# Kernel optimization log

Hardware: AMD Instinct MI355X
Metric: run time of the kernel (lower is better)

## Reference

```python
import jax
import jax.numpy as jnp
from jax import lax

D_MODEL = 1024
BATCH = 16
SEQ = 2048
DEPTH = 4

GRID_W = 64
CTX_LEN = 256
QBLK = 128
ROPE_THETA = 10000.0
EPS = 1e-6
NEG = -1e30
DH = 64
N_BRANCH = 4
BR_WIDTH = 8 * DH
H_A = 8
Q_LORA = 256
KV_LORA = 128
NOPE_A = 64
ROPE_A = 32
V_A = 64
H_B = 8
KV_B = 2
WINDOW = 128
H_C = 8
KH_MAX = 8
KW = 16
H_D = 8
KV_D = 2
D_FF = 256 * (-(-8 * D_MODEL // (3 * 256)))
MOD_CHUNKS = 6

IN_SPLITS = (
    ('a_cq', Q_LORA), ('a_ckv', KV_LORA), ('a_kr', ROPE_A),
    ('b_q', H_B * DH), ('b_k', KV_B * DH), ('b_v', KV_B * DH),
    ('c_q', H_C * DH), ('c_k', H_C * DH), ('c_v', H_C * DH),
    ('d_q', H_D * DH), ('d_k', KV_D * DH), ('d_v', KV_D * DH),
    ('gate', N_BRANCH * D_MODEL),
)
IN_COLS = sum(w for _, w in IN_SPLITS)


def rmsnorm(x, g):
    xf = x.astype(jnp.float32)
    y = xf * lax.rsqrt(jnp.mean(xf * xf, axis=-1, keepdims=True) + EPS)
    return (y * g.astype(jnp.float32)).astype(x.dtype)


def split_cols(p):
    out = {}
    off = 0
    for name, w in IN_SPLITS:
        out[name] = p[..., off:off + w]
        off += w
    return out


def heads(t, h):
    return t.reshape(t.shape[0], t.shape[1], h, t.shape[-1] // h)


def rope_1d(x, pos):
    d = x.shape[-1]
    inv = ROPE_THETA ** (-jnp.arange(d // 2, dtype=jnp.float32) * 2.0 / d)
    ang = pos.astype(jnp.float32)[:, None] * inv[None, :]
    cos = jnp.cos(ang)[:, None, :]
    sin = jnp.sin(ang)[:, None, :]
    xf = x.astype(jnp.float32)
    x1, x2 = xf[..., :d // 2], xf[..., d // 2:]
    return jnp.concatenate([x1 * cos - x2 * sin, x2 * cos + x1 * sin], axis=-1).astype(x.dtype)


def axial_rope(x, rows_pos, cols_pos):
    h = x.shape[-1] // 2
    return jnp.concatenate([rope_1d(x[..., :h], rows_pos), rope_1d(x[..., h:], cols_pos)], axis=-1)


def attend_dense(q, k, v, scale, sink=None):
    B, Tq, Hkv, G, dk = q.shape
    nb = Tq // QBLK
    qb = jnp.moveaxis(q.reshape(B, nb, QBLK, Hkv, G, dk), 1, 0)

    def block(qi):
        s = jnp.einsum('bqhgd,bkhd->bhgqk', qi, k, preferred_element_type=jnp.float32) * scale
        if sink is not None:
            sk = jnp.broadcast_to(sink.astype(jnp.float32)[None, :, :, None, None], s.shape[:-1] + (1,))
            p = jax.nn.softmax(jnp.concatenate([s, sk], axis=-1), axis=-1)[..., :-1]
        else:
            p = jax.nn.softmax(s, axis=-1)
        return jnp.einsum('bhgqk,bkhd->bqhgd', p.astype(v.dtype), v)

    o = lax.map(block, qb)
    return jnp.moveaxis(o, 0, 1).reshape(B, Tq, Hkv * G * v.shape[-1])


def attend_window(q, k, v, ck, cv, sink, scale):
    B, T, Hkv, G, d = q.shape
    L = ck.shape[1]
    nb = T // QBLK
    pad = ((0, 0), (QBLK, QBLK), (0, 0), (0, 0))

    def band(t):
        tp = jnp.pad(t, pad).reshape(B, nb + 2, QBLK, Hkv, t.shape[-1])
        tb = jnp.concatenate([tp[:, :-2], tp[:, 1:-1], tp[:, 2:]], axis=2)
        return jnp.moveaxis(tb, 1, 0)

    kb, vb = band(k), band(v)
    qb = jnp.moveaxis(q.reshape(B, nb, QBLK, Hkv, G, d), 1, 0)
    qi = jnp.arange(QBLK)[:, None] + QBLK
    kj = jnp.arange(3 * QBLK)[None, :]
    near = jnp.abs(qi - kj) <= WINDOW
    nloc = 3 * QBLK

    def block(args):
        n, qn, kn, vn = args
        kabs = n * QBLK - QBLK + kj
        valid = near & (kabs >= 0) & (kabs < T)
        s_loc = jnp.einsum('bqhgd,bkhd->bhgqk', qn, kn, preferred_element_type=jnp.float32) * scale
        s_loc = jnp.where(valid, s_loc, NEG)
        s_ctx = jnp.einsum('bqhgd,bkhd->bhgqk', qn, ck, preferred_element_type=jnp.float32) * scale
        s_snk = jnp.broadcast_to(sink.astype(jnp.float32)[None, :, :, None, None], s_loc.shape[:-1] + (1,))
        p = jax.nn.softmax(jnp.concatenate([s_loc, s_ctx, s_snk], axis=-1), axis=-1)
        p_loc = p[..., :nloc].astype(v.dtype)
        p_ctx = p[..., nloc:nloc + L].astype(v.dtype)
        return jnp.einsum('bhgqk,bkhd->bqhgd', p_loc, vn) + jnp.einsum('bhgqk,bkhd->bqhgd', p_ctx, cv)

    o = lax.map(block, (jnp.arange(nb), qb, kb, vb))
    return jnp.moveaxis(o, 0, 1).reshape(B, T, Hkv * G * d)


def attend_neighbourhood(q, k, v, ck, cv, rpb, scale):
    B, T, H, d = q.shape
    rows = T // GRID_W
    kh = min(KH_MAX, rows)
    nk = kh * GRID_W
    kg = k.reshape(B, rows, GRID_W, H, d)
    vg = v.reshape(B, rows, GRID_W, H, d)
    qg = jnp.moveaxis(q.reshape(B, rows, GRID_W, H, d), 1, 0)
    qc = jnp.arange(GRID_W)
    c0 = jnp.clip(qc - KW // 2, 0, GRID_W - KW)
    kc = jnp.arange(nk) % GRID_W
    kr_off = jnp.arange(nk) // GRID_W
    col_ok = (kc[None, :] >= c0[:, None]) & (kc[None, :] < c0[:, None] + KW)
    dc_idx = jnp.clip(kc[None, :] - qc[:, None], -(KW - 1), KW - 1) + (KW - 1)
    L = ck.shape[1]

    def row(args):
        r, qr = args
        r0 = jnp.clip(r - kh // 2, 0, rows - kh)
        kr = lax.dynamic_slice_in_dim(kg, r0, kh, axis=1).reshape(B, nk, H, d)
        vr = lax.dynamic_slice_in_dim(vg, r0, kh, axis=1).reshape(B, nk, H, d)
        dr_idx = jnp.clip(r0 + kr_off - r, -(KH_MAX - 1), KH_MAX - 1) + (KH_MAX - 1)
        bias = rpb[:, dr_idx[None, :], dc_idx].astype(jnp.float32)
        s_loc = jnp.einsum('bqhd,bkhd->bhqk', qr, kr, preferred_element_type=jnp.float32) * scale + bias
        s_loc = jnp.where(col_ok, s_loc, NEG)
        s_ctx = jnp.einsum('bqhd,bkhd->bhqk', qr, ck, preferred_element_type=jnp.float32) * scale
        p = jax.nn.softmax(jnp.concatenate([s_loc, s_ctx], axis=-1), axis=-1)
        p_loc = p[..., :nk].astype(v.dtype)
        p_ctx = p[..., nk:nk + L].astype(v.dtype)
        return jnp.einsum('bhqk,bkhd->bqhd', p_loc, vr) + jnp.einsum('bhqk,bkhd->bqhd', p_ctx, cv)

    o = lax.map(row, (jnp.arange(rows), qg))
    return jnp.moveaxis(o, 0, 1).reshape(B, T, H * d)


def gated_merge(gate_pre, branches, w_branch, w_out):
    o = jnp.stack(branches, axis=2)
    up = jnp.einsum('btnw,nwd->btnd', o, w_branch)
    g = jax.nn.sigmoid(gate_pre.reshape(up.shape))
    return jnp.sum(g * up, axis=2) @ w_out


def swiglu(u, w1, w2):
    a, b = jnp.split(u @ w1, 2, axis=-1)
    return (jax.nn.silu(a) * b) @ w2


def token_mixers(ux, uc, rows_pos, cols_pos, ctx_out, w_in, g_a_q, g_a_kv, w_a_uq, w_a_ukv,
                 sink_b, rpb_c, g_d_q, g_d_k, w_branch, w_out):
    B, T, _ = ux.shape
    L = uc.shape[1]
    px = split_cols(ux @ w_in)
    pc = split_cols(uc @ w_in)
    rope = lambda t: axial_rope(t, rows_pos, cols_pos)
    g_b = H_B // KV_B
    g_d = H_D // KV_D
    s_a = (NOPE_A + ROPE_A) ** -0.5
    s_h = DH ** -0.5

    def mla_q(p):
        return heads(rmsnorm(p['a_cq'], g_a_q) @ w_a_uq, H_A)

    def mla_kv(p, rotate):
        kv = heads(rmsnorm(p['a_ckv'], g_a_kv) @ w_a_ukv, H_A)
        kr = p['a_kr'][:, :, None, :]
        if rotate:
            kr = rope(kr)
        k = jnp.concatenate([kv[..., :NOPE_A], jnp.broadcast_to(kr, kv.shape[:-1] + (ROPE_A,))], axis=-1)
        return k, kv[..., NOPE_A:]

    qa = mla_q(px)
    qa = jnp.concatenate([qa[..., :NOPE_A], rope(qa[..., NOPE_A:])], axis=-1)
    ka, va = mla_kv(px, True)
    kca, vca = mla_kv(pc, False)
    oa = attend_dense(qa[:, :, :, None], jnp.concatenate([ka, kca], axis=1),
                      jnp.concatenate([va, vca], axis=1), s_a)

    qb = rope(heads(px['b_q'], H_B)).reshape(B, T, KV_B, g_b, DH)
    kb = rope(heads(px['b_k'], KV_B))
    vb = heads(px['b_v'], KV_B)
    kcb = heads(pc['b_k'], KV_B)
    vcb = heads(pc['b_v'], KV_B)
    sink = sink_b.reshape(KV_B, g_b)
    ob = attend_window(qb, kb, vb, kcb, vcb, sink, s_h)

    kcc = heads(pc['c_k'], H_C)
    vcc = heads(pc['c_v'], H_C)
    oc = attend_neighbourhood(heads(px['c_q'], H_C), heads(px['c_k'], H_C), heads(px['c_v'], H_C),
                              kcc, vcc, rpb_c, s_h)

    qd = rope(rmsnorm(heads(px['d_q'], H_D), g_d_q)).reshape(B, T, KV_D, g_d, DH)
    kd = rope(rmsnorm(heads(px['d_k'], KV_D), g_d_k))
    vd = heads(px['d_v'], KV_D)
    kcd = rmsnorm(heads(pc['d_k'], KV_D), g_d_k)
    vcd = heads(pc['d_v'], KV_D)
    od = attend_dense(qd, jnp.concatenate([kd, kcd], axis=1), jnp.concatenate([vd, vcd], axis=1), s_h)

    yx = gated_merge(px['gate'], (oa, ob, oc, od), w_branch, w_out)
    if not ctx_out:
        return yx, None

    oca = attend_dense(mla_q(pc)[:, :, :, None], kca, vca, s_a)
    ocb = attend_dense(heads(pc['b_q'], H_B).reshape(B, L, KV_B, g_b, DH), kcb, vcb, s_h, sink)
    occ = attend_dense(heads(pc['c_q'], H_C)[:, :, :, None], kcc, vcc, s_h)
    ocd = attend_dense(rmsnorm(heads(pc['d_q'], H_D), g_d_q).reshape(B, L, KV_D, g_d, DH), kcd, vcd, s_h)
    yc = gated_merge(pc['gate'], (oca, ocb, occ, ocd), w_branch, w_out)
    return yx, yc


def setup_inputs(seed: int = 0) -> dict:
    key = jax.random.key(seed)
    ks = jax.random.split(key, 23)
    f32 = jnp.float32

    def nrm(k, shape, std):
        return jax.random.normal(k, shape, f32) * std

    def gain(k, n):
        return 1.0 + 0.05 * jax.random.normal(k, (DEPTH, n), f32)

    L = DEPTH
    return {
        'x': nrm(ks[0], (BATCH, SEQ, D_MODEL), 1.0),
        'c': nrm(ks[1], (BATCH, D_MODEL), 1.0),
        'ctx': nrm(ks[2], (BATCH, CTX_LEN, D_MODEL), 1.0),
        'c_ctx': nrm(ks[3], (D_MODEL,), 1.0),
        'w_mod': nrm(ks[4], (L, D_MODEL, MOD_CHUNKS * D_MODEL), 0.5 * D_MODEL ** -0.5),
        'b_mod': nrm(ks[5], (L, MOD_CHUNKS * D_MODEL), 0.02),
        'g_pre_mix': gain(ks[6], D_MODEL),
        'g_post_mix': gain(ks[7], D_MODEL),
        'g_pre_ffn': gain(ks[8], D_MODEL),
        'g_post_ffn': gain(ks[9], D_MODEL),
        'w_in': nrm(ks[10], (L, D_MODEL, IN_COLS), D_MODEL ** -0.5),
        'g_a_q': gain(ks[11], Q_LORA),
        'g_a_kv': gain(ks[12], KV_LORA),
        'w_a_uq': nrm(ks[13], (L, Q_LORA, H_A * (NOPE_A + ROPE_A)), Q_LORA ** -0.5),
        'w_a_ukv': nrm(ks[14], (L, KV_LORA, H_A * (NOPE_A + V_A)), KV_LORA ** -0.5),
        'sink_b': nrm(ks[15], (L, H_B), 0.5),
        'rpb_c': nrm(ks[16], (L, H_C, 2 * KH_MAX - 1, 2 * KW - 1), 0.2),
        'g_d_q': gain(ks[17], DH),
        'g_d_k': gain(ks[18], DH),
        'w_branch': nrm(ks[19], (L, N_BRANCH, BR_WIDTH, D_MODEL), BR_WIDTH ** -0.5),
        'w_out': nrm(ks[20], (L, D_MODEL, D_MODEL), D_MODEL ** -0.5),
        'w_ffn_in': nrm(ks[21], (L, D_MODEL, 2 * D_FF), D_MODEL ** -0.5),
        'w_ffn_out': nrm(ks[22], (L, D_FF, D_MODEL), D_FF ** -0.5),
    }
# ... rest of the reference not shown
```

## Files before the change

### kernel.hip

```cpp
#include <hip/hip_runtime.h>
#include <hip/hip_cooperative_groups.h>
#include <cstdio>
#include <cstdint>
namespace cg = cooperative_groups;

typedef unsigned short bf16_t;
typedef short bf16x8 __attribute__((ext_vector_type(8)));
typedef short bf16x4 __attribute__((ext_vector_type(4)));
typedef float f32x4 __attribute__((ext_vector_type(4)));
typedef float f32x2 __attribute__((ext_vector_type(2)));
typedef unsigned u32x2 __attribute__((ext_vector_type(2)));
typedef unsigned u32x4 __attribute__((ext_vector_type(4)));
#define DEV __device__ __forceinline__

constexpr int DM = 1024, NBATCH = 16, SEQ = 2048, CTX = 256, DEPTH = 4;
constexpr int NCH = 2, BPC = NBATCH / NCH, LAT_C = BPC * SEQ, CTX_C = BPC * CTX, MC = LAT_C + CTX_C, MTOT = MC * NCH;
constexpr int INC = 7584, NPROJ = 3584, NWIN = 7680, PJLD = 2816, DFF = 2816, VTROWS = 1280;
#ifndef REP_G
#define REP_G 1
#endif
#ifndef REP_M
#define REP_M 1
#endif
#ifndef REP_A
#define REP_A 1
#endif
constexpr float LOG2E = 1.4426950408889634f;
constexpr int LST = 72;
constexpr int TILE_E = 128 * LST;
constexpr int SMEM_BYTES = 4 * TILE_E * 2 + 1024;

struct P {
    const float *x, *c, *ctx, *c_ctx, *w_mod, *b_mod, *g_pre_mix, *g_post_mix, *g_pre_ffn, *g_post_ffn, *w_in, *g_a_q, *g_a_kv,
        *w_a_uq, *w_a_ukv, *sink_b, *rpb_c, *g_d_q, *g_d_k, *w_branch, *w_out, *w_ffn_in, *w_ffn_out;
    float* out;
    bf16_t *WinT, *WuqT, *WukvT, *WbrT, *WoutT, *Wf1T, *Wf2T;
    float* mod; f32x2 *rt16, *rt8; float* hc;
    bf16_t *U, *YC, *PJ, *QA, *KN, *VT, *O, *MB, *ACT;
    unsigned char* G;
    unsigned* barw;
};

typedef __bf16 bf16v2 __attribute__((ext_vector_type(2)));
DEV unsigned pk_bf16(float lo, float hi) { bf16v2 v = __builtin_convertvector((f32x2){lo, hi}, bf16v2); return __builtin_bit_cast(unsigned, v); }
DEV float bf2f(unsigned short v) { return __uint_as_float(((unsigned)v) << 16); }
DEV void store4(bf16_t* p, f32x4 v) { u32x2 w; w.x = pk_bf16(v[0], v[1]); w.y = pk_bf16(v[2], v[3]); *(u32x2*)p = w; }
DEV float fexp2(float x) { return __builtin_amdgcn_exp2f(x); }
DEV float frcp(float x) { return __builtin_amdgcn_rcpf(x); }
DEV float wave_sum(float v) {
    v += __shfl_xor(v, 1); v += __shfl_xor(v, 2); v += __shfl_xor(v, 4); v += __shfl_xor(v, 8); v += __shfl_xor(v, 16); v += __shfl_xor(v, 32); return v;
}
DEV int ltid() { int t = threadIdx.x & 255; asm volatile("" : "+v"(t)); return t; }
DEV int uni(int v) { return __builtin_amdgcn_readfirstlane(v); }
DEV f32x4 mfma16(bf16x8 a, bf16x8 b, f32x4 c) { return __builtin_amdgcn_mfma_f32_16x16x32_bf16(a, b, c, 0, 0, 0); }

template <int NFT, bool SWAP>
DEV void gemm_mainloop(const bf16_t* __restrict__ A, int lda, const bf16_t* __restrict__ Bt, int ldb, int K, f32x4 (&acc)[NFT][4], bf16_t* sm) {
    const int tid = ltid(), lane = tid & 63, wid = uni(tid >> 6), wm = wid & 1, wn = wid >> 1, fr = lane & 15, fq = lane >> 4;
    bf16_t* sA = sm; bf16_t* sB = sm + 2 * TILE_E;
    const int lrow = tid >> 3, lc8 = (tid & 7) * 8;
    const bf16_t* ga = A + (size_t)lrow * lda + lc8;
    const bf16_t* gb = Bt + (size_t)lrow * ldb + lc8;
    u32x4 ra[4], rb[NFT];
#pragma unroll
    for (int ft = 0; ft < NFT; ++ft)
#pragma unroll
        for (int tt = 0; tt < 4; ++tt) acc[ft][tt] = (f32x4){0.f, 0.f, 0.f, 0.f};
#pragma unroll
    for (int i = 0; i < 4; ++i) ra[i] = *(const u32x4*)(ga + (size_t)(i * 32) * lda);
#pragma unroll
    for (int i = 0; i < NFT; ++i) rb[i] = *(const u32x4*)(gb + (size_t)(i * 32) * ldb);
#pragma unroll
    for (int i = 0; i < 4; ++i) *(u32x4*)(sA + (lrow + i * 32) * LST + lc8) = ra[i];
#pragma unroll
    for (int i = 0; i < NFT; ++i) *(u32x4*)(sB + (lrow + i * 32) * LST + lc8) = rb[i];
    const int nk = K >> 6;
    if (nk > 1) {
#pragma unroll
        for (int i = 0; i < 4; ++i) ra[i] = *(const u32x4*)(ga + (size_t)(i * 32) * lda + 64);
#pragma unroll
        for (int i = 0; i < NFT; ++i) rb[i] = *(const u32x4*)(gb + (size_t)(i * 32) * ldb + 64);
    }
    __syncthreads();
    for (int kt = 0; kt < nk; ++kt) {
        const int cur = kt & 1;
        if (kt + 1 < nk) {
            const int nx = cur ^ 1;
#pragma unroll
            for (int i = 0; i < 4; ++i) *(u32x4*)(sA + nx * TILE_E + (lrow + i * 32) * LST + lc8) = ra[i];
#pragma unroll
            for (int i = 0; i < NFT; ++i) *(u32x4*)(sB + nx * TILE_E + (lrow + i * 32) * LST + lc8) = rb[i];
        }
        if (kt + 2 < nk) {
            const int ko = (kt + 2) * 64;
#pragma unroll
            for (int i = 0; i < 4; ++i) ra[i] = *(const u32x4*)(ga + (size_t)(i * 32) * lda + ko);
#pragma unroll
            for (int i = 0; i < NFT; ++i) rb[i] = *(const u32x4*)(gb + (size_t)(i * 32) * ldb + ko);
        }
        __builtin_amdgcn_sched_barrier(0);
        const bf16_t* cA = sA + cur * TILE_E + (wm * 64 + fr) * LST + fq * 8;
        const bf16_t* cB = sB + cur * TILE_E + (wn * NFT * 16 + fr) * LST + fq * 8;
#pragma unroll
        for (int ks = 0; ks < 2; ++ks) {
            bf16x8 af[4], wf[NFT];
#pragma unroll
            for (int tt = 0; tt < 4; ++tt) af[tt] = *(const bf16x8*)(cA + tt * 16 * LST + ks * 32);
#pragma unroll
            for (int ft = 0; ft < NFT; ++ft) wf[ft] = *(const bf16x8*)(cB + ft * 16 * LST + ks * 32);
#pragma unroll
            for (int ft = 0; ft < NFT; ++ft)
#pragma unroll
                for (int tt = 0; tt < 4; ++tt) acc[ft][tt] = SWAP ? mfma16(af[tt], wf[ft], acc[ft][tt]) : mfma16(wf[ft], af[tt], acc[ft][tt]);
        }
        __syncthreads();
    }
}

DEV bool tile_xcd(int q, int x, int nM, int nN, int& m, int& n) {
    const int j = q >> 5, w = q & 31;
    const int pp = (((j >> 1) * 8 + x) << 1) + (j & 1);
    const int npn = nN >> 2;
    if (pp >= (nM >> 3) * npn) return false;
    const int pm = pp / npn, pn = pp - pm * npn;
    m = pm * 8 + (w & 7); n = pn * 4 + (w >> 3);
    return true;
}
#define TILE_LOOP(nM, nN) const int x_ = bid & 7, spx_ = G >> 3; int mt, nt; for (int q_ = bid >> 3; tile_xcd(q_, x_, nM, nN, mt, nt); q_ += spx_)

DEV int srccol(int mapid, int n) {
    switch (mapid) {
    case 0:
        if (n < 2816) { const int rho = n & 255; n = (n & ~255) + ((rho >> 5) & 3) * 64 + (rho >> 7) * 32 + (rho & 31); }
        if (n < 384) return n;
        if (n < 896) return n - 384 + 416;
        if (n < 1024) return n - 896 + 928;
// ... 322 lines not shown
        }
#pragma unroll
        for (int i = 0; i < 2; ++i) { const int id = tid + i * 256; const int dv = id >> 3, c = id & 7; *(u32x4*)(Vs + buf * VS_E + dv * 72 + c * 8) = rv[i]; }
    };

    f32x4 o[4][2]; float mrun[2], lsum[2];
#pragma unroll
    for (int q = 0; q < 2; ++q) { mrun[q] = -1e30f; lsum[q] = 0.f;
#pragma unroll
        for (int d = 0; d < 4; ++d) o[d][q] = (f32x4){0.f, 0.f, 0.f, 0.f}; }

    gload(0); lstore(0); gload(1); __syncthreads();
    for (int it = 0; it < ntf; ++it) {
        const int cur = it & 1;
        if (it + 1 < ntf) lstore(cur ^ 1);
        if (it + 2 < ntf) gload(it + 2);
        __builtin_amdgcn_sched_barrier(0);
        const int kt = ktlo + it - 4;
        bool active = it < nt;
        int r = 0, r0 = 0;
        if (MODE == 2 && !ctxq && it >= 4) { r = 2 * qt + (wid >> 1); r0 = min(max(r - 4, 0), 24); active = active && (kt >= r0 && kt < r0 + 8); }
        if (active) {
            f32x4 s[4][2];
            const bf16_t* kb = Ks + cur * KS_E + fr * KST + fq * 8;
            bf16x8 kf[4][NKS];
#pragma unroll
            for (int k4 = 0; k4 < 4; ++k4)
#pragma unroll
                for (int ks = 0; ks < NKS; ++ks) kf[k4][ks] = *(const bf16x8*)(kb + k4 * 16 * KST + ks * 32);
            __builtin_amdgcn_sched_barrier(0);
#pragma unroll
            for (int k4 = 0; k4 < 4; ++k4) {
#pragma unroll
                for (int q = 0; q < 2; ++q) s[k4][q] = (f32x4){0.f, 0.f, 0.f, 0.f};
#pragma unroll
                for (int ks = 0; ks < NKS; ++ks)
#pragma unroll
                    for (int q = 0; q < 2; ++q) s[k4][q] = mfma16(kf[k4][ks], qf[q][ks], s[k4][q]);
            }
            const bf16_t* vb = Vs + cur * VS_E + fr * 72 + fq * 4;
            bf16x8 vf[4][2];
#pragma unroll
            for (int d = 0; d < 4; ++d)
#pragma unroll
                for (int kb2 = 0; kb2 < 2; ++kb2) {
                    const u32x2 lo = *(const u32x2*)(vb + d * 16 * 72 + kb2 * 32), hi = *(const u32x2*)(vb + d * 16 * 72 + kb2 * 32 + 16);
                    u32x4 w; w.x = lo.x; w.y = lo.y; w.z = hi.x; w.w = hi.y;
                    vf[d][kb2] = __builtin_bit_cast(bf16x8, w);
                }
            __builtin_amdgcn_sched_barrier(0);
            if (!ctxq && it >= 4) {
                if (MODE == 1) {
#pragma unroll
                    for (int q = 0; q < 2; ++q) {
                        const int qpos = tok0 + q * 16 + fr;
#pragma unroll
                        for (int k4 = 0; k4 < 4; ++k4)
#pragma unroll
                            for (int j = 0; j < 4; ++j) { const int d = qpos - (kt * 64 + k4 * 16 + fq * 4 + j); if (d > 128 || d < -128) s[k4][q][j] = -1e30f; }
                    }
                }
                if (MODE == 2) {
#pragma unroll
                    for (int q = 0; q < 2; ++q) {
                        const int qc = (wid & 1) * 32 + q * 16 + fr; const int c0 = min(max(qc - 8, 0), 48);
                        const int bbase = (kt - r + 7) * 31 + 15 - qc;
#pragma unroll
                        for (int k4 = 0; k4 < 4; ++k4)
#pragma unroll
                            for (int j = 0; j < 4; ++j) {
                                const int kc = k4 * 16 + fq * 4 + j; const bool ok = (kc >= c0 && kc < c0 + 16);
                                const float bv = bias_s[ok ? bbase + kc : 0];
                                s[k4][q][j] = ok ? s[k4][q][j] + bv : -1e30f;
                            }
                    }
                }
            }
            bf16x8 pf[2][2];
#pragma unroll
            for (int q = 0; q < 2; ++q) {
                float mx = -1e30f;
#pragma unroll
                for (int k4 = 0; k4 < 4; ++k4) mx = fmaxf(mx, fmaxf(fmaxf(s[k4][q][0], s[k4][q][1]), fmaxf(s[k4][q][2], s[k4][q][3])));
                mx = fmaxf(mx, __shfl_xor(mx, 16)); mx = fmaxf(mx, __shfl_xor(mx, 32));
                const bool need = mx > mrun[q] + 8.f;
                if (__builtin_amdgcn_ballot_w64(need) != 0ull) {
                    const float mnew = need ? mx : mrun[q]; const float alpha = fexp2(mrun[q] - mnew); mrun[q] = mnew;
                    lsum[q] = lsum[q] * alpha;
#pragma unroll
                    for (int d = 0; d < 4; ++d) o[d][q] = o[d][q] * alpha;
                }
                const float mcur = mrun[q];
                float ps = 0.f;
#pragma unroll
                for (int k4 = 0; k4 < 4; ++k4)
#pragma unroll
                    for (int j = 0; j < 4; ++j) { const float e = fexp2(s[k4][q][j] - mcur); s[k4][q][j] = e; ps += e; }
                lsum[q] += ps;
#pragma unroll
                for (int kb2 = 0; kb2 < 2; ++kb2) {
                    u32x4 w; w.x = pk_bf16(s[2 * kb2][q][0], s[2 * kb2][q][1]); w.y = pk_bf16(s[2 * kb2][q][2], s[2 * kb2][q][3]);
                    w.z = pk_bf16(s[2 * kb2 + 1][q][0], s[2 * kb2 + 1][q][1]); w.w = pk_bf16(s[2 * kb2 + 1][q][2], s[2 * kb2 + 1][q][3]);
                    pf[q][kb2] = __builtin_bit_cast(bf16x8, w);
                }
            }
#pragma unroll
            for (int d = 0; d < 4; ++d)
#pragma unroll
                for (int kb2 = 0; kb2 < 2; ++kb2)
#pragma unroll
                    for (int q = 0; q < 2; ++q) o[d][q] = mfma16(vf[d][kb2], pf[q][kb2], o[d][q]);
        }
        __syncthreads();
    }
#pragma unroll
    for (int q = 0; q < 2; ++q) {
        float l = lsum[q]; l += __shfl_xor(l, 16); l += __shfl_xor(l, 32);
        if (MODE == 1) l += fexp2(p.sink_b[layer * 8 + head] * LOG2E - mrun[q]);
        const float inv = 1.f / l;
        bf16_t* dst = p.O + (size_t)(qrow0 + q * 16 + fr) * 2048 + MODE * 512 + head * 64 + fq * 4;
#pragma unroll
        for (int d = 0; d < 4; ++d) store4(dst + d * 16, o[d][q] * inv);
    }
}

DEV void merge_tile(const P& p, int ch, int mt, int nt, bf16_t* sm) {
    const int tid_ = ltid(), lane = tid_ & 63, wid = uni(tid_ >> 6), wm = wid & 1, wn = wid >> 1, fr = lane & 15, fq = lane >> 4;
    const int m0 = mt * 128, n0 = nt * 64;
    f32x4 tot[2][4];
#pragma unroll
    for (int ft = 0; ft < 2; ++ft)
#pragma unroll
        for (int tt = 0; tt < 4; ++tt) tot[ft][tt] = (f32x4){0.f, 0.f, 0.f, 0.f};
    for (int n = 0; n < 4; ++n) {
        f32x4 u[2][4];
        gemm_mainloop<2, false>(p.O + (size_t)m0 * 2048 + n * 512, 2048, p.WbrT + ((size_t)n * 1024 + n0) * 512, 512, 512, u, sm);
#pragma unroll
        for (int tt = 0; tt < 4; ++tt) {
            const unsigned char* gp = p.G + (size_t)(m0 + wm * 64 + tt * 16 + fr) * 4096 + n * 1024 + n0 + wn * 32 + fq * 4;
#pragma unroll
            for (int ft = 0; ft < 2; ++ft) {
                const unsigned w = *(const unsigned*)(gp + ft * 16);
                f32x4 g; g[0] = (float)(w & 255u); g[1] = (float)((w >> 8) & 255u); g[2] = (float)((w >> 16) & 255u); g[3] = (float)(w >> 24);
                tot[ft][tt] = tot[ft][tt] + (g * (1.f / 255.f)) * u[ft][tt];
            }
        }
    }
#pragma unroll
    for (int tt = 0; tt < 4; ++tt) {
        bf16_t* dst = p.MB + (size_t)(m0 + wm * 64 + tt * 16 + fr) * 1024 + n0 + wn * 32 + fq * 4;
        store4(dst, tot[0][tt]); store4(dst + 16, tot[1][tt]);
    }
}
DEV void store_tile_T(const f32x4 (&acc)[4][4], bf16_t* base, int ld, int row0, int col0) {
    const int tid_ = ltid(), lane = tid_ & 63, wid = uni(tid_ >> 6), wm = wid & 1, wn = wid >> 1, fr = lane & 15, fq = lane >> 4;
#pragma unroll
    for (int tt = 0; tt < 4; ++tt) {
        bf16_t* dst = base + (size_t)(row0 + wm * 64 + tt * 16 + fr) * ld + col0 + wn * 64 + fq * 4;
#pragma unroll
        for (int ft = 0; ft < 4; ++ft) store4(dst + ft * 16, acc[ft][tt]);
    }
}

namespace pg8 {
#define PG8_LAS __attribute__((address_space(3)))
constexpr int BM = 256, BK = 64, HALF = 128, HTB = HALF * BK * 2  , STAGE_BYTES = 8 * HTB, NXCD = 8, WGM = 8;

__host__ __device__ __forceinline__ int lds_byte(int r, int c) { const int st = (r >> 4) * 2 + (c >> 5), rr = r & 15, cc = c & 31, ob = rr * 64 + cc * 2; return st * 1024 + (ob ^ (((ob >> 9) & 1) << 5)); }
__host__ __device__ __forceinline__ void stage_rc(int b, int& R, int& C) { const int st = b / 1024, sb = b % 1024, swz = sb ^ (((sb >> 9) & 1) << 5); R = (st >> 1) * 16 + swz / 64; C = (st & 1) * 32 + (swz % 64) / 2; }
__host__ __device__ __forceinline__ int perm32(int rho) { const int n = rho >> 4, i = rho & 15; return 8 * (i >> 2) + 4 * n + (i & 3); }

struct Unit { int pm, pn; };
struct Gemm { const bf16_t* A; const bf16_t* Bt; int M, N, K; };

template <class Epi, class Sched, bool ALIGN_EPI = false, bool SP2 = false, bool SWAPMMA = false>
__device__ __forceinline__ void gemm_phase(PG8_LAS unsigned char* lds, const Gemm g, const Sched& S, const Epi& E) {
    const int tid = threadIdx.x, wid = __builtin_amdgcn_readfirstlane(tid >> 6), lane = tid & 63, wr = wid >> 2, wc = wid & 3, fr = lane & 15, fq = lane >> 4;
    const int K = g.K, nt = K / BK;
    unsigned voffA[2], voffB[2];
#pragma unroll
    for (int i = 0; i < 2; ++i) { int R, C; stage_rc(tid * 16 + i * 8192, R, C); const int Rb = Epi::PERM ? ((R & ~31) + perm32(R & 31)) : R;
        voffA[i] = (unsigned)(R * K + C) * 2u; voffB[i] = (unsigned)(Rb * K + C) * 2u; }
    const size_t kstep = (size_t)(BK * 2);
    const size_t hstep = (size_t)HALF * K * 2;
    const size_t tstep = 2 * hstep;
    const unsigned ldsw = (unsigned)wid * 1024u;
    const int aoff = lds_byte(wr * 64 + fr, fq * 8), boff = lds_byte(wc * 32 + fr, fq * 8);
#define PG8_SA(b, h) (((b) * 2 + (h)) * HTB)
#define PG8_SB(b, h) ((4 + (b) * 2 + (h)) * HTB)
#define PG8_STAGE(bufoff, gbase, voff) do { _Pragma("unroll") for (int _i = 0; _i < 2; ++_i) \
        __builtin_amdgcn_global_load_lds((const unsigned*)((const char*)(gbase) + (voff)[_i]), (PG8_LAS unsigned*)(lds + (bufoff) + ldsw + _i * 8192), 16, 0, 0); } while (0)
#define PG8_LDA(dst, b, h) do { _Pragma("unroll") for (int m = 0; m < 4; ++m) _Pragma("unroll") for (int k = 0; k < 2; ++k) dst[m][k] = *(const PG8_LAS bf16x8*)(lds + PG8_SA(b, h) + aoff + m * 2048 + k * 1024); } while (0)
#define PG8_LDB(dst, b, h) do { _Pragma("unroll") for (int n = 0; n < 2; ++n) _Pragma("unroll") for (int k = 0; k < 2; ++k) dst[n][k] = *(const PG8_LAS bf16x8*)(lds + PG8_SB(b, h) + boff + n * 2048 + k * 1024); } while (0)
#define PG8_MMA(ai, bj, At, Bt) do { __builtin_amdgcn_s_setprio(1); _Pragma("unroll") for (int m = 0; m < 4; ++m) _Pragma("unroll") for (int n = 0; n < 2; ++n) _Pragma("unroll") for (int k = 0; k < 2; ++k) \
        acc[ai][bj][m][n] = SWAPMMA ? __builtin_amdgcn_mfma_f32_16x16x32_bf16(At[m][k], Bt[n][k], acc[ai][bj][m][n], 0, 0, 0) : __builtin_amdgcn_mfma_f32_16x16x32_bf16(Bt[n][k], At[m][k], acc[ai][bj][m][n], 0, 0, 0); __builtin_amdgcn_s_setprio(0); } while (0)
#define PG8_WAIT_V(n) asm volatile("s_waitcnt vmcnt(" #n ")" ::: "memory")
#define PG8_WAIT_L(n) asm volatile("s_waitcnt lgkmcnt(" #n ")" ::: "memory")
#define PG8_BAR __builtin_amdgcn_s_barrier()
#define PG8_SCHED __builtin_amdgcn_sched_barrier(0)
    Unit cur, nxt; int ui = 0;
    if (!S.next(0, cur)) return;
    f32x4 acc[2][2][4][2];
#pragma unroll
    for (int a = 0; a < 2; ++a)
#pragma unroll
        for (int b = 0; b < 2; ++b)
#pragma unroll
            for (int m = 0; m < 4; ++m)
#pragma unroll
                for (int n = 0; n < 2; ++n) acc[a][b][m][n] = (f32x4){0.f, 0.f, 0.f, 0.f};
    bf16x8 At[4][2], B0[2][2], B1[2][2];
    const char* cA = (const char*)g.A + (size_t)cur.pm * tstep; const char* cB = (const char*)g.Bt + (size_t)cur.pn * tstep;
    S.a_ready(cur);
    if constexpr (SP2) {
        PG8_STAGE(PG8_SB(0, 0), cB, voffB); PG8_STAGE(PG8_SB(0, 1), cB + hstep, voffB); PG8_STAGE(PG8_SA(0, 0), cA, voffA); PG8_STAGE(PG8_SA(0, 1), cA + hstep, voffA);
        if (wr == 1) PG8_BAR;
        PG8_WAIT_V(2); PG8_BAR;
        PG8_STAGE(PG8_SB(1, 0), cB + kstep, voffB); PG8_STAGE(PG8_SA(1, 0), cA + kstep, voffA); PG8_STAGE(PG8_SB(1, 1), cB + hstep + kstep, voffB);
        PG8_WAIT_V(6); PG8_BAR;
    } else {
        PG8_STAGE(PG8_SB(0, 0), cB, voffB); PG8_STAGE(PG8_SA(0, 0), cA, voffA); PG8_STAGE(PG8_SB(0, 1), cB + hstep, voffB); PG8_STAGE(PG8_SA(0, 1), cA + hstep, voffA);
        if (wr == 1) PG8_BAR;
        PG8_WAIT_V(4); PG8_BAR;
        PG8_STAGE(PG8_SB(1, 0), cB + kstep, voffB); PG8_STAGE(PG8_SA(1, 0), cA + kstep, voffA); PG8_STAGE(PG8_SB(1, 1), cB + hstep + kstep, voffB);
        PG8_WAIT_V(6); PG8_BAR;
    }
    for (;;) {
        const bool has_next = S.next(ui + 1, nxt);
        const char* nA = has_next ? (const char*)g.A + (size_t)nxt.pm * tstep : cA; const char* nB = has_next ? (const char*)g.Bt + (size_t)nxt.pn * tstep : cB;
        for (int t = 0; t < nt; t += 2) {
            const bool last = (t == nt - 2);
            const char* a1 = cA + (size_t)(t + 1) * kstep;
            const char* a2 = last ? nA : cA + (size_t)(t + 2) * kstep; const char* b2 = last ? nB : cB + (size_t)(t + 2) * kstep;
            const char* a3 = a2 + kstep; const char* b3 = b2 + kstep;
            if (last && has_next) S.a_ready(nxt);
            if constexpr (SP2) {
            PG8_LDB(B0, 0, 0); PG8_LDB(B1, 0, 1); PG8_SCHED; PG8_LDA(At, 0, 0); PG8_STAGE(PG8_SA(1, 1), a1 + hstep, voffA);
            PG8_WAIT_V(8); PG8_WAIT_L(0); PG8_BAR; PG8_MMA(0, 0, At, B0); PG8_MMA(0, 1, At, B1); PG8_BAR; PG8_SCHED;
            PG8_LDA(At, 0, 1); PG8_STAGE(PG8_SB(0, 0), b2, voffB); PG8_STAGE(PG8_SB(0, 1), b2 + hstep, voffB); PG8_STAGE(PG8_SA(0, 0), a2, voffA);
            PG8_WAIT_V(8); PG8_WAIT_L(0); PG8_BAR; PG8_MMA(1, 0, At, B0); PG8_MMA(1, 1, At, B1); PG8_BAR; PG8_SCHED;
            PG8_LDB(B0, 1, 0); PG8_LDB(B1, 1, 1); PG8_SCHED; PG8_LDA(At, 1, 0); PG8_STAGE(PG8_SA(0, 1), a2 + hstep, voffA);
            PG8_WAIT_V(8); PG8_WAIT_L(0); PG8_BAR; PG8_MMA(0, 0, At, B0); PG8_MMA(0, 1, At, B1); PG8_BAR; PG8_SCHED;
            PG8_LDA(At, 1, 1); PG8_STAGE(PG8_SB(1, 0), b3, voffB); PG8_STAGE(PG8_SB(1, 1), b3 + hstep, voffB); PG8_STAGE(PG8_SA(1, 0), a3, voffA);
            PG8_WAIT_V(8); PG8_WAIT_L(0); PG8_BAR; PG8_MMA(1, 0, At, B0); PG8_MMA(1, 1, At, B1); PG8_BAR; PG8_SCHED;
            } else {
            PG8_LDB(B0, 0, 0); PG8_SCHED; PG8_LDA(At, 0, 0); PG8_STAGE(PG8_SA(1, 1), a1 + hstep, voffA);
            PG8_WAIT_L(8); PG8_BAR; PG8_WAIT_L(0); PG8_MMA(0, 0, At, B0); PG8_BAR; PG8_SCHED;
            PG8_LDB(B1, 0, 1); PG8_STAGE(PG8_SB(0, 0), b2, voffB);
            PG8_BAR; PG8_WAIT_L(0); PG8_MMA(0, 1, At, B1); PG8_BAR;
            PG8_LDA(At, 0, 1); PG8_STAGE(PG8_SA(0, 0), a2, voffA);
            PG8_BAR; PG8_WAIT_L(0); PG8_MMA(1, 0, At, B0); PG8_BAR; PG8_SCHED;
            PG8_STAGE(PG8_SB(0, 1), b2 + hstep, voffB);
            PG8_WAIT_V(6); PG8_BAR; PG8_MMA(1, 1, At, B1); PG8_BAR;
            PG8_LDB(B0, 1, 0); PG8_SCHED; PG8_LDA(At, 1, 0); PG8_STAGE(PG8_SA(0, 1), a2 + hstep, voffA);
            PG8_WAIT_L(8); PG8_BAR; PG8_WAIT_L(0); PG8_MMA(0, 0, At, B0); PG8_BAR; PG8_SCHED;
            PG8_LDB(B1, 1, 1); PG8_STAGE(PG8_SB(1, 0), b3, voffB);
            PG8_BAR; PG8_WAIT_L(0); PG8_MMA(0, 1, At, B1); PG8_BAR;
            PG8_LDA(At, 1, 1); PG8_STAGE(PG8_SA(1, 0), a3, voffA);
            PG8_BAR; PG8_WAIT_L(0); PG8_MMA(1, 0, At, B0); PG8_BAR; PG8_SCHED;
            PG8_STAGE(PG8_SB(1, 1), b3 + hstep, voffB);
// ... 120 lines not shown
        const int slab = u.pn * 256 + wc * 64; const bool lat = u.pm * 256 < LAT_C;
        if (slab >= 2752) return;
#pragma unroll
        for (int ai = 0; ai < 2; ++ai)
#pragma unroll
            for (int m = 0; m < 4; ++m) {
                f32x4 v[4] = {acc[ai][0][m][0], acc[ai][0][m][1], acc[ai][1][m][0], acc[ai][1][m][1]};
                gemm1_row(v, u.pm * 256 + ai * 128 + wr * 64 + m * 16 + fr, slab, lat, *pp, layer, fq);
            }
    }
};

#define LAS __attribute__((address_space(3)))
#define XB_TMO      128
#define XB_XCNT(j)  (256  + 64 * (j))
#define XB_XSUB(j)  (1280 + 64 * (j))
#define XB_XGEN(j)  (2304 + 64 * (j))
#define XB_TOP      3328
#define XB_TOPGEN   3392
#define XCD_BAR_WORDS 3456
#define XB_SPIN_CAP (1u << 18)

__device__ __forceinline__ unsigned xb_ld(unsigned* p)              { return __hip_atomic_load(p, __ATOMIC_RELAXED, __HIP_MEMORY_SCOPE_AGENT); }
__device__ __forceinline__ unsigned xb_add(unsigned* p, unsigned v) { return __hip_atomic_fetch_add(p, v, __ATOMIC_RELAXED, __HIP_MEMORY_SCOPE_AGENT); }
__device__ __forceinline__ unsigned xb_xcc_id() { return (unsigned)__builtin_amdgcn_s_getreg((3 << 11) | 20) & 0xFu; }
#define XB_SPIN(cond, bar) do { unsigned _sp = 0; while (cond) { __builtin_amdgcn_s_sleep(1); \
    if ((++_sp & 255u) == 0u) { if (xb_ld(&(bar)[XB_TMO])) break; if (_sp > XB_SPIN_CAP) { atomicAdd(&(bar)[XB_TMO], 1u); break; } } } } while (0)

struct XcdBarrier {
    unsigned* bar; unsigned x;
    volatile LAS unsigned* st;
};

__device__ __forceinline__ XcdBarrier xcd_barrier_post(unsigned* bar, volatile LAS unsigned* st) {
    XcdBarrier b; b.bar = bar; b.x = xb_xcc_id(); b.st = st;
    if (threadIdx.x == 0) (void)xb_add(&bar[XB_XCNT(b.x)], 1u);
    return b;
}
__device__ __forceinline__ void xcd_barrier_complete(unsigned* bar, unsigned x, unsigned& nloc, unsigned& nx) {
    const unsigned G = gridDim.x * gridDim.y * gridDim.z;
    unsigned sum, cnt, mine, sp = 0u;
    for (;;) {
        sum = 0u; cnt = 0u; mine = 0u;
#pragma unroll
        for (unsigned j = 0; j < 16; ++j) { const unsigned c = xb_ld(&bar[XB_XCNT(j)]); sum += c; cnt += (c > 0u) ? 1u : 0u; mine = (j == x) ? c : mine; }
        if (sum == G) break;
        __builtin_amdgcn_s_sleep(1);
        if ((++sp & 255u) == 0u) { if (xb_ld(&bar[XB_TMO])) break; if (sp > XB_SPIN_CAP) { atomicAdd(&bar[XB_TMO], 1u); break; } }
    }
    nloc = mine > 0u ? mine : 1u; nx = cnt > 0u ? cnt : 1u;
}

__device__ __forceinline__ void xcd_barrier(const XcdBarrier& b) {
    asm volatile("s_waitcnt vmcnt(0)" ::: "memory");
    __syncthreads();
    if (threadIdx.x == 0) {
        unsigned* bar = b.bar;
        __builtin_amdgcn_s_waitcnt(0);
        unsigned nloc = b.st[0], nx = b.st[1];
        if (nloc == 0u) { xcd_barrier_complete(bar, b.x, nloc, nx); b.st[0] = nloc; b.st[1] = nx; }
        const unsigned old = xb_add(&bar[XB_XSUB(b.x)], 1u);
        const unsigned gen = old / nloc;
        if (old + 1u == (gen + 1u) * nloc) {
            __builtin_amdgcn_fence(__ATOMIC_RELEASE, "agent");
            asm volatile("s_waitcnt vmcnt(0)" ::: "memory");
            const unsigned og = xb_add(&bar[XB_TOP], 1u);
            const unsigned tg = og / nx;
            if (og + 1u == (tg + 1u) * nx) xb_add(&bar[XB_TOPGEN], 1u);
            else XB_SPIN(xb_ld(&bar[XB_TOPGEN]) == tg, bar);
            __builtin_amdgcn_fence(__ATOMIC_ACQUIRE, "agent");
            xb_add(&bar[XB_XGEN(b.x)], 1u);
            asm volatile("s_waitcnt vmcnt(0)" ::: "memory");
        } else {
            XB_SPIN(xb_ld(&bar[XB_XGEN(b.x)]) == gen, bar);
            __builtin_amdgcn_fence(__ATOMIC_ACQUIRE, "agent");
            asm volatile("s_waitcnt vmcnt(0)" ::: "memory");
        }
    }
    __syncthreads();
}

typedef const __attribute__((address_space(4))) P* PP;
#define FRESH_P PP q_ = pp0; asm volatile("" : "+s"(q_)); const P& p = *(const P*)q_;
constexpr int DYN_LDS = 2 * SMEM_BYTES + 64;
__global__ void __launch_bounds__(512, 2) mega(P pv_) {
    cg::grid_group grid = cg::this_grid();
    PP pp0 = (PP)__builtin_amdgcn_kernarg_segment_ptr();
    extern __shared__ __attribute__((aligned(16))) unsigned char lds_dyn[];
    const int half = __builtin_amdgcn_readfirstlane((int)threadIdx.x >> 8);
    unsigned char* smraw = lds_dyn + half * SMEM_BYTES;
    bf16_t* sm = (bf16_t*)smraw;
    PG8_LAS unsigned char* ldsL = (PG8_LAS unsigned char*)lds_dyn;
    const int bid = blockIdx.x, G = gridDim.x, vb = bid * 2 + half, VG = G * 2, tid = threadIdx.x & 255;
    const int xcd_ = bid & 7, slot_ = (bid >> 3) * 2 + half, nslot_ = (G >> 3) * 2;
    const bool xok_ = (G & 7) == 0;
#define XLOOP(N, var) for (int var##u_ = xok_ ? slot_ : vb, var = xok_ ? xcd_ * ((N) >> 3) + slot_ : vb; var##u_ < (xok_ ? ((N) >> 3) : (N)); var##u_ += (xok_ ? nslot_ : VG), var += (xok_ ? nslot_ : VG))
    {
        FRESH_P
        volatile LAS unsigned* xst = (volatile LAS unsigned*)(ldsL + 2 * SMEM_BYTES);
        if (threadIdx.x == 0) { xst[0] = 0u; xst[1] = 0u; }
        __syncthreads();
        const XcdBarrier xb0 = xcd_barrier_post(p.barw, xst);
        if (threadIdx.x == 0) xst[2] = xb0.x;
        __syncthreads();
    }
#define GBAR() do { FRESH_P XcdBarrier b_; b_.bar = p.barw; b_.st = (volatile LAS unsigned*)(ldsL + 2 * SMEM_BYTES); b_.x = b_.st[2]; xcd_barrier(b_); } while (0)

    { FRESH_P
    for (int i = vb * 256 + tid; i < 64 * 16 + 64 * 8; i += VG * 256) {
        if (i < 1024) { const int pos = i >> 4, k = i & 15; const float inv = fexp2(-(float)k * (13.287712379549449f / 16.f)); const float a = (float)pos * inv; p.rt16[i] = (f32x2){__cosf(a), __sinf(a)}; }
        else { const int q = i - 1024; const int pos = q >> 3, k = q & 7; const float inv = fexp2(-(float)k * (13.287712379549449f / 8.f)); const float a = (float)pos * inv; p.rt8[q] = (f32x2){__cosf(a), __sinf(a)}; }
    }
    for (int t = vb; t < 384 + CONV_TILES; t += VG) { if (t < 384) mod_item(p, t, smraw); else conv_job(p, 0, t - 384, (float*)smraw); }
    }
    GBAR();
    { FRESH_P r_phase(p, 0, 0, vb, VG, 0, MTOT); }
    GBAR();

    for (int layer = 0; layer < DEPTH; ++layer) {
        for (int ch = 0; ch < NCH; ++ch) {
            { FRESH_P
              const bf16_t* A = p.U + (size_t)ch * MC * 1024;
              { pg8::Gemm g{A, p.WinT, MC, 2816, 1024}; XSched S{11, 792, G, bid}; EpiGemm1 E{&p, layer};
                pg8::gemm_phase<EpiGemm1, XSched, true, true, false>(ldsL, g, S, E); }
              { pg8::Gemm g{A, p.WinT + (size_t)2816 * 1024, MC, 768, 1024}; XSched S{3, 216, G, (bid + G - (792 % G)) % G}; EpiVT E{p.VT};
                pg8::gemm_phase<EpiVT, XSched, true, true, true>(ldsL, g, S, E); }
              { pg8::Gemm g{A, p.WinT + (size_t)NPROJ * 1024, MC, 4096, 1024}; XSched S{16, 1152, G, (bid + G - (1008 % G)) % G}; EpiGate E{p.G};
                pg8::gemm_phase<EpiGate, XSched, true, true, false>(ldsL, g, S, E); }
            }
            GBAR();
            { FRESH_P
              XLOOP(1024, t) attn_item<2>(p, layer, t, false, smraw);
              XLOOP(1024, t) attn_item<1>(p, layer, t, false, smraw);
              XLOOP(2016, q) stage2_tile(p, q / 14, q % 14, smraw);
              XLOOP(128, t) attn_item<1>(p, layer, t, true, smraw);
              XLOOP(128, t) attn_item<2>(p, layer, t, true, smraw);
              XLOOP(128, t) attn_item<3>(p, layer, t, true, smraw);
            }
            GBAR();
            { FRESH_P
              XLOOP(1024, t) attn_item<0>(p, layer, t, false, smraw);
              XLOOP(1024, t) attn_item<3>(p, layer, t, false, smraw);
              XLOOP(128, t) attn_item<0>(p, layer, t, true, smraw);
            }
            GBAR();
            { FRESH_P XLOOP(2304, t) merge_tile(p, ch, t >> 4, t & 15, sm); }
            GBAR();
            { FRESH_P pg8::Gemm g{p.MB, p.WoutT, MC, 1024, 1024}; XSched S{4, 288, G, bid}; EpiStoreT E{p.YC, 1024, 0};
              pg8::gemm_phase<EpiStoreT, XSched, true, true, false>(ldsL, g, S, E); }
            GBAR();
            { FRESH_P r_phase(p, 1, layer, vb, VG, ch * MC, (ch + 1) * MC); }
            if (ch + 1 == NCH) GBAR();
        }
        { FRESH_P pg8::Gemm g{p.U, p.Wf1T, MTOT, 2 * DFF, 1024}; XSched S{22, 3168, G, bid}; EpiSwiglu E{p.ACT};
          pg8::gemm_phase<EpiSwiglu, XSched, true, true, false>(ldsL, g, S, E); }
        GBAR();
        { FRESH_P pg8::Gemm g{p.ACT, p.Wf2T, MTOT, 1024, DFF}; XSched S{4, 576, G, bid}; EpiStoreT E{p.U, 1024, 0};
          pg8::gemm_phase<EpiStoreT, XSched, true, true, false>(ldsL, g, S, E); }
        GBAR();
        { FRESH_P r_phase(p, 2, layer, vb, VG, 0, MTOT);
          if (layer + 1 < DEPTH) { for (int t = vb; t < CONV_TILES; t += VG) conv_job(p, layer + 1, t, (float*)smraw); } }
        GBAR();
    }
}

extern "C" void kernel_launch(void* const* d_in, const int* in_sizes, int n_in, void* d_out, int out_size, void* d_ws, size_t ws_size, hipStream_t stream) {
    static int grid_blocks = 0;
    if (!grid_blocks) {
        int dev = 0, cus = 0, per_cu = 0;
        (void)hipGetDevice(&dev);
        (void)hipDeviceGetAttribute(&cus, hipDeviceAttributeMultiprocessorCount, dev);
        if (hipFuncSetAttribute((const void*)mega, hipFuncAttributeMaxDynamicSharedMemorySize, DYN_LDS) != hipSuccess) fprintf(stderr, "hipFuncSetAttribute failed\n");
        (void)hipOccupancyMaxActiveBlocksPerMultiprocessor(&per_cu, mega, 512, DYN_LDS);
        grid_blocks = cus;
    }
    P p{};
    const float** f = (const float**)&p;
    for (int i = 0; i < 23; ++i) f[i] = (const float*)d_in[i];
    p.out = (float*)d_out;
    unsigned char* w = (unsigned char*)d_ws; size_t off = 0;
    auto take = [&](size_t bytes) { void* r = w + off; off += (bytes + 255) & ~(size_t)255; return r; };
    p.WinT = (bf16_t*)take((size_t)NWIN * 1024 * 2);
    p.WuqT = (bf16_t*)take((size_t)768 * 256 * 2);
    p.WukvT = (bf16_t*)take((size_t)1024 * 128 * 2);
    p.WbrT = (bf16_t*)take((size_t)4 * 1024 * 512 * 2);
    p.WoutT = (bf16_t*)take((size_t)1024 * 1024 * 2);
    p.Wf1T = (bf16_t*)take((size_t)2 * DFF * 1024 * 2);
    p.Wf2T = (bf16_t*)take((size_t)1024 * DFF * 2);
    p.mod = (float*)take((size_t)DEPTH * 17 * 6144 * 4);
    p.rt16 = (f32x2*)take(64 * 16 * 8);
    p.rt8 = (f32x2*)take(64 * 8 * 8);
    p.hc = (float*)take((size_t)NBATCH * CTX * 1024 * 4);
    p.U = (bf16_t*)take((size_t)MTOT * 1024 * 2);
    p.G = (unsigned char*)take((size_t)MC * 4096);
    p.barw = (unsigned*)take((size_t)XCD_BAR_WORDS * 4);
    unsigned char* R = (unsigned char*)take(0);
    p.PJ = (bf16_t*)take((size_t)MC * PJLD * 2);
    p.QA = (bf16_t*)take((size_t)MC * 768 * 2);
    p.KN = (bf16_t*)take((size_t)MC * 512 * 2);
    p.VT = (bf16_t*)take((size_t)VTROWS * MC * 2);
    p.O = (bf16_t*)take((size_t)MC * 2048 * 2);
    p.YC = p.O;
    p.MB = p.PJ;
    p.ACT = (bf16_t*)R;
    if (off > ws_size) { fprintf(stderr, "workspace too small: need %zu have %zu\n", off, ws_size); return; }
    (void)hipMemsetAsync(p.barw, 0, (size_t)XCD_BAR_WORDS * 4, stream);
    void* args[] = {&p};
    hipError_t e = hipLaunchCooperativeKernel((void*)mega, dim3(grid_blocks), dim3(512), args, DYN_LDS, stream);
    if (e != hipSuccess) fprintf(stderr, "cooperative launch failed: %s (grid %d)\n", hipGetErrorString(e), grid_blocks);
}
```

Baseline: 12.64 ms.

## Use permlane swaps in softmax, unconditional rescale, flatten attention work loops

The attention softmax now reduces row max and sum with permlane16/32 swap intrinsics instead of shuffles, and drops the ballot-guarded lazy rescale in favour of an unconditional online-softmax rescale every tile. The XCD-aware XLOOP distribution is replaced by single flat loops over all attention and merge items, so work types interleave across blocks in one stream. Block id and grid size are pinned into SGPRs with asm barriers, and a grid barrier is added after every chunk rather than only the last. The unconditional rescale adds exp and multiply work per tile, the flat loop gives up XCD L2 locality for better load balance, and the extra barrier adds sync cost.

```diff
diff --git a/kernel.hip b/kernel.hip
--- a/kernel.hip
+++ b/kernel.hip
@@ -52,6 +52,10 @@
 }
 DEV int ltid() { int t = threadIdx.x & 255; asm volatile("" : "+v"(t)); return t; }
 DEV int uni(int v) { return __builtin_amdgcn_readfirstlane(v); }
+DEV float xmax16(float x) { auto r = __builtin_amdgcn_permlane16_swap(__float_as_uint(x), __float_as_uint(x), false, false); return fmaxf(__uint_as_float(r[0]), __uint_as_float(r[1])); }
+DEV float xmax32(float x) { auto r = __builtin_amdgcn_permlane32_swap(__float_as_uint(x), __float_as_uint(x), false, false); return fmaxf(__uint_as_float(r[0]), __uint_as_float(r[1])); }
+DEV float xadd16(float x) { auto r = __builtin_amdgcn_permlane16_swap(__float_as_uint(x), __float_as_uint(x), false, false); return __uint_as_float(r[0]) + __uint_as_float(r[1]); }
+DEV float xadd32(float x) { auto r = __builtin_amdgcn_permlane32_swap(__float_as_uint(x), __float_as_uint(x), false, false); return __uint_as_float(r[0]) + __uint_as_float(r[1]); }
 DEV f32x4 mfma16(bf16x8 a, bf16x8 b, f32x4 c) { return __builtin_amdgcn_mfma_f32_16x16x32_bf16(a, b, c, 0, 0, 0); }
 
 template <int NFT, bool SWAP>
@@ -540,21 +544,16 @@
                 float mx = -1e30f;
 #pragma unroll
                 for (int k4 = 0; k4 < 4; ++k4) mx = fmaxf(mx, fmaxf(fmaxf(s[k4][q][0], s[k4][q][1]), fmaxf(s[k4][q][2], s[k4][q][3])));
-                mx = fmaxf(mx, __shfl_xor(mx, 16)); mx = fmaxf(mx, __shfl_xor(mx, 32));
-                const bool need = mx > mrun[q] + 8.f;
-                if (__builtin_amdgcn_ballot_w64(need) != 0ull) {
-                    const float mnew = need ? mx : mrun[q]; const float alpha = fexp2(mrun[q] - mnew); mrun[q] = mnew;
-                    lsum[q] = lsum[q] * alpha;
-#pragma unroll
-                    for (int d = 0; d < 4; ++d) o[d][q] = o[d][q] * alpha;
-                }
-                const float mcur = mrun[q];
+                mx = xmax32(xmax16(mx));
+                const float mnew = fmaxf(mrun[q], mx); const float alpha = fexp2(mrun[q] - mnew); mrun[q] = mnew;
                 float ps = 0.f;
 #pragma unroll
                 for (int k4 = 0; k4 < 4; ++k4)
 #pragma unroll
-                    for (int j = 0; j < 4; ++j) { const float e = fexp2(s[k4][q][j] - mcur); s[k4][q][j] = e; ps += e; }
-                lsum[q] += ps;
+                    for (int j = 0; j < 4; ++j) { const float e = fexp2(s[k4][q][j] - mnew); s[k4][q][j] = e; ps += e; }
+                lsum[q] = lsum[q] * alpha + ps;
+#pragma unroll
+                for (int d = 0; d < 4; ++d) o[d][q] = o[d][q] * alpha;
 #pragma unroll
                 for (int kb2 = 0; kb2 < 2; ++kb2) {
                     u32x4 w; w.x = pk_bf16(s[2 * kb2][q][0], s[2 * kb2][q][1]); w.y = pk_bf16(s[2 * kb2][q][2], s[2 * kb2][q][3]);
@@ -573,7 +572,7 @@
     }
 #pragma unroll
     for (int q = 0; q < 2; ++q) {
-        float l = lsum[q]; l += __shfl_xor(l, 16); l += __shfl_xor(l, 32);
+        float l = xadd32(xadd16(lsum[q]));
         if (MODE == 1) l += fexp2(p.sink_b[layer * 8 + head] * LOG2E - mrun[q]);
         const float inv = 1.f / l;
         bf16_t* dst = p.O + (size_t)(qrow0 + q * 16 + fr) * 2048 + MODE * 512 + head * 64 + fq * 4;
@@ -633,7 +632,8 @@
 
 template <class Epi, class Sched, bool ALIGN_EPI = false, bool SP2 = false, bool SWAPMMA = false>
 __device__ __forceinline__ void gemm_phase(PG8_LAS unsigned char* lds, const Gemm g, const Sched& S, const Epi& E) {
-    const int tid = threadIdx.x, wid = __builtin_amdgcn_readfirstlane(tid >> 6), lane = tid & 63, wr = wid >> 2, wc = wid & 3, fr = lane & 15, fq = lane >> 4;
+    int tid = threadIdx.x; asm volatile("" : "+v"(tid));
+    const int wid = __builtin_amdgcn_readfirstlane(tid >> 6), lane = tid & 63, wr = wid >> 2, wc = wid & 3, fr = lane & 15, fq = lane >> 4;
     const int K = g.K, nt = K / BK;
     unsigned voffA[2], voffB[2];
 #pragma unroll
@@ -920,6 +920,7 @@
 
 typedef const __attribute__((address_space(4))) P* PP;
 #define FRESH_P PP q_ = pp0; asm volatile("" : "+s"(q_)); const P& p = *(const P*)q_;
+#define FRESH_BG int bidL = bid, GL = G; asm volatile("" : "+s"(bidL), "+s"(GL));
 constexpr int DYN_LDS = 2 * SMEM_BYTES + 64;
 __global__ void __launch_bounds__(512, 2) mega(P pv_) {
     cg::grid_group grid = cg::this_grid();
@@ -930,9 +931,6 @@
     bf16_t* sm = (bf16_t*)smraw;
     PG8_LAS unsigned char* ldsL = (PG8_LAS unsigned char*)lds_dyn;
     const int bid = blockIdx.x, G = gridDim.x, vb = bid * 2 + half, VG = G * 2, tid = threadIdx.x & 255;
-    const int xcd_ = bid & 7, slot_ = (bid >> 3) * 2 + half, nslot_ = (G >> 3) * 2;
-    const bool xok_ = (G & 7) == 0;
-#define XLOOP(N, var) for (int var##u_ = xok_ ? slot_ : vb, var = xok_ ? xcd_ * ((N) >> 3) + slot_ : vb; var##u_ < (xok_ ? ((N) >> 3) : (N)); var##u_ += (xok_ ? nslot_ : VG), var += (xok_ ? nslot_ : VG))
     {
         FRESH_P
         volatile LAS unsigned* xst = (volatile LAS unsigned*)(ldsL + 2 * SMEM_BYTES);
@@ -957,43 +955,43 @@
 
     for (int layer = 0; layer < DEPTH; ++layer) {
         for (int ch = 0; ch < NCH; ++ch) {
-            { FRESH_P
+            { FRESH_P FRESH_BG
               const bf16_t* A = p.U + (size_t)ch * MC * 1024;
-              { pg8::Gemm g{A, p.WinT, MC, 2816, 1024}; XSched S{11, 792, G, bid}; EpiGemm1 E{&p, layer};
+              { pg8::Gemm g{A, p.WinT, MC, 2816, 1024}; XSched S{11, 792, GL, bidL}; EpiGemm1 E{&p, layer};
                 pg8::gemm_phase<EpiGemm1, XSched, true, true, false>(ldsL, g, S, E); }
-              { pg8::Gemm g{A, p.WinT + (size_t)2816 * 1024, MC, 768, 1024}; XSched S{3, 216, G, (bid + G - (792 % G)) % G}; EpiVT E{p.VT};
+              { pg8::Gemm g{A, p.WinT + (size_t)2816 * 1024, MC, 768, 1024}; XSched S{3, 216, GL, (bidL + GL - (792 % GL)) % GL}; EpiVT E{p.VT};
                 pg8::gemm_phase<EpiVT, XSched, true, true, true>(ldsL, g, S, E); }
-              { pg8::Gemm g{A, p.WinT + (size_t)NPROJ * 1024, MC, 4096, 1024}; XSched S{16, 1152, G, (bid + G - (1008 % G)) % G}; EpiGate E{p.G};
+              { pg8::Gemm g{A, p.WinT + (size_t)NPROJ * 1024, MC, 4096, 1024}; XSched S{16, 1152, GL, (bidL + GL - (1008 % GL)) % GL}; EpiGate E{p.G};
                 pg8::gemm_phase<EpiGate, XSched, true, true, false>(ldsL, g, S, E); }
             }
             GBAR();
-            { FRESH_P
-              XLOOP(1024, t) attn_item<2>(p, layer, t, false, smraw);
-              XLOOP(1024, t) attn_item<1>(p, layer, t, false, smraw);
-              XLOOP(2016, q) stage2_tile(p, q / 14, q % 14, smraw);
-              XLOOP(128, t) attn_item<1>(p, layer, t, true, smraw);
-              XLOOP(128, t) attn_item<2>(p, layer, t, true, smraw);
-              XLOOP(128, t) attn_item<3>(p, layer, t, true, smraw);
-            }
+            { FRESH_P for (int t = vb; t < 1024 + 1024 + 2016 + 384; t += VG) {
+                if (t < 1024) attn_item<2>(p, layer, t, false, smraw);
+                else if (t < 2048) attn_item<1>(p, layer, t - 1024, false, smraw);
+                else if (t < 4064) { const int q = t - 2048; stage2_tile(p, q / 14, q % 14, smraw); }
+                else if (t < 4192) attn_item<1>(p, layer, t - 4064, true, smraw);
+                else if (t < 4320) attn_item<2>(p, layer, t - 4192, true, smraw);
+                else attn_item<3>(p, layer, t - 4320, true, smraw);
+            } }
             GBAR();
-            { FRESH_P
-              XLOOP(1024, t) attn_item<0>(p, layer, t, false, smraw);
-              XLOOP(1024, t) attn_item<3>(p, layer, t, false, smraw);
-              XLOOP(128, t) attn_item<0>(p, layer, t, true, smraw);
-            }
+            { FRESH_P for (int t = vb; t < 1024 + 1024 + 128; t += VG) {
+                if (t < 1024) attn_item<0>(p, layer, t, false, smraw);
+                else if (t < 2048) attn_item<3>(p, layer, t - 1024, false, smraw);
+                else attn_item<0>(p, layer, t - 2048, true, smraw);
+            } }
             GBAR();
-            { FRESH_P XLOOP(2304, t) merge_tile(p, ch, t >> 4, t & 15, sm); }
+            { FRESH_P for (int t = vb; t < 144 * 16; t += VG) merge_tile(p, ch, t >> 4, t & 15, sm); }
             GBAR();
-            { FRESH_P pg8::Gemm g{p.MB, p.WoutT, MC, 1024, 1024}; XSched S{4, 288, G, bid}; EpiStoreT E{p.YC, 1024, 0};
+            { FRESH_P FRESH_BG pg8::Gemm g{p.MB, p.WoutT, MC, 1024, 1024}; XSched S{4, 288, GL, bidL}; EpiStoreT E{p.YC, 1024, 0};
               pg8::gemm_phase<EpiStoreT, XSched, true, true, false>(ldsL, g, S, E); }
             GBAR();
             { FRESH_P r_phase(p, 1, layer, vb, VG, ch * MC, (ch + 1) * MC); }
-            if (ch + 1 == NCH) GBAR();
-        }
-        { FRESH_P pg8::Gemm g{p.U, p.Wf1T, MTOT, 2 * DFF, 1024}; XSched S{22, 3168, G, bid}; EpiSwiglu E{p.ACT};
+            GBAR();
+        }
+        { FRESH_P FRESH_BG pg8::Gemm g{p.U, p.Wf1T, MTOT, 2 * DFF, 1024}; XSched S{22, 3168, GL, bidL}; EpiSwiglu E{p.ACT};
           pg8::gemm_phase<EpiSwiglu, XSched, true, true, false>(ldsL, g, S, E); }
         GBAR();
-        { FRESH_P pg8::Gemm g{p.ACT, p.Wf2T, MTOT, 1024, DFF}; XSched S{4, 576, G, bid}; EpiStoreT E{p.U, 1024, 0};
+        { FRESH_P FRESH_BG pg8::Gemm g{p.ACT, p.Wf2T, MTOT, 1024, DFF}; XSched S{4, 576, GL, bidL}; EpiStoreT E{p.U, 1024, 0};
           pg8::gemm_phase<EpiStoreT, XSched, true, true, false>(ldsL, g, S, E); }
         GBAR();
         { FRESH_P r_phase(p, 2, layer, vb, VG, 0, MTOT);
```

Result: faster. 12.38 ms (-2.1%).
